# Performance work log

Hardware: AMD Instinct MI355X
Metric: run time of the kernel (lower is better)

Reference implementation:

```python
import math
import jax, jax.numpy as jnp
from jax import lax
import numpy as np

D_MODEL = 1024
BATCH = 16
SEQ = 4096
DEPTH = 4


DA_HEADS = 4
DA_QK_DIM = 64
DA_V_DIM = 2 * DA_QK_DIM
DA_WIDTH = DA_HEADS * DA_V_DIM
Q_BLOCK = 128
HG_HEADS = 4
HG_K = 128
HG_V = 128
HG_KW = HG_HEADS * HG_K
HG_WIDTH = HG_HEADS * HG_V
HG_CHUNK = 64
SG_GROUPS = 8
SG_CHUNK = 128
SG_WIDTH = D_MODEL
SG_GROUP_DIM = SG_WIDTH // SG_GROUPS
REL_BUCKETS = 32
REL_MAX_DIST = 128
D_FF = -(-8 * D_MODEL // (3 * 256)) * 256
N_EVEN = (DEPTH + 1) // 2
N_ODD = DEPTH // 2
EVEN_SPLITS = (DA_WIDTH, DA_WIDTH, DA_WIDTH, HG_KW, HG_KW, HG_KW, HG_WIDTH, HG_WIDTH)
EVEN_IN = sum(EVEN_SPLITS)
ODD_IN = 2 * SG_WIDTH
EPS = 1e-6


def rms_norm(x, gain):
    xf = x.astype(jnp.float32)
    y = xf * lax.rsqrt(jnp.mean(xf * xf, axis=-1, keepdims=True) + EPS)
    return (y * gain.astype(jnp.float32)).astype(x.dtype)


def rel_bucket(rel):
    half = REL_BUCKETS // 2
    max_exact = half // 2
    ret = jnp.where(rel > 0, half, 0)
    n = jnp.abs(rel)
    nf = jnp.maximum(n, 1).astype(jnp.float32)
    large = max_exact + (jnp.log(nf / max_exact) / math.log(REL_MAX_DIST / max_exact)
                         * (half - max_exact)).astype(jnp.int32)
    large = jnp.minimum(large, half - 1)
    return ret + jnp.where(n < max_exact, n, large)


def diff_attention(q, k, v, lam, rel_bias):
    b, s, h, _ = q.shape
    n_blk = s // Q_BLOCK
    q = q * (DA_QK_DIM ** -0.5)
    q_blocks = q.reshape(b, n_blk, Q_BLOCK, h, 2 * DA_QK_DIM).transpose(1, 0, 3, 2, 4)
    k = k.transpose(0, 2, 1, 3)
    k1, k2 = k[..., :DA_QK_DIM], k[..., DA_QK_DIM:]
    v = v.transpose(0, 2, 1, 3)
    k_pos = jnp.arange(s, dtype=jnp.int32)

    def one_block(args):
        qb, blk = args
        q_pos = blk * Q_BLOCK + jnp.arange(Q_BLOCK, dtype=jnp.int32)
        bias = rel_bias[rel_bucket(k_pos[None, :] - q_pos[:, None])]
        bias = bias.astype(jnp.float32).transpose(2, 0, 1)[None]
        s1 = jnp.einsum('bhqd,bhkd->bhqk', qb[..., :DA_QK_DIM], k1).astype(jnp.float32) + bias
        s2 = jnp.einsum('bhqd,bhkd->bhqk', qb[..., DA_QK_DIM:], k2).astype(jnp.float32) + bias
        p = jax.nn.softmax(s1, axis=-1) - lam * jax.nn.softmax(s2, axis=-1)
        return jnp.einsum('bhqk,bhkd->bhqd', p.astype(v.dtype), v)

    o = lax.map(one_block, (q_blocks, jnp.arange(n_blk, dtype=jnp.int32)))
    return o.transpose(1, 0, 3, 2, 4).reshape(b, s, h, DA_V_DIM)


def forget_gate(z, lb):
    z = z.astype(jnp.float32)
    lb = lb.reshape(HG_HEADS, HG_K)
    log_f = jnp.logaddexp(jnp.log(lb), jnp.log1p(-lb) + jax.nn.log_sigmoid(z))
    k = (1.0 - lb) * jax.nn.sigmoid(-z)
    return log_f, k


def chunk_gla(q, k, v, log_f):
    b, s, h, dk = q.shape
    dv = v.shape[-1]
    n = s // HG_CHUNK

    def to_chunks(t):
        return t.reshape(b, n, HG_CHUNK, h, t.shape[-1]).transpose(1, 0, 3, 2, 4)

    qc, kc, vc, lc = to_chunks(q), to_chunks(k), to_chunks(v), to_chunks(log_f)
    mask = jnp.tril(jnp.ones((HG_CHUNK, HG_CHUNK), dtype=bool))[:, :, None]

    def step(state, inp):
        q_, k_, v_, l_ = inp
        cum = jnp.cumsum(l_, axis=-2)
        o_inter = jnp.einsum('bhck,bhkv->bhcv', q_ * jnp.exp(cum), state)
        diff = cum[..., :, None, :] - cum[..., None, :, :]
        decay = jnp.exp(jnp.where(mask, diff, -jnp.inf))
        att = jnp.einsum('bhik,bhjk,bhijk->bhij', q_, k_, decay)
        o = o_inter + jnp.einsum('bhij,bhjv->bhiv', att, v_)
        last = cum[..., -1:, :]
        state = (jnp.exp(last[..., 0, :])[..., None] * state
                 + jnp.einsum('bhck,bhcv->bhkv', k_ * jnp.exp(last - cum), v_))
        return state, o

    s0 = jnp.zeros((b, h, dk, dv), jnp.float32)
    _, o = lax.scan(step, s0, (qc, kc, vc, lc))
    return o.transpose(1, 0, 3, 2, 4).reshape(b, s, h, dv)


def hgrn2_bidir(q, z_fwd, z_bwd, i, lb_fwd, lb_bwd):
    lf_f, k_f = forget_gate(z_fwd, lb_fwd)
    lf_b, k_b = forget_gate(z_bwd, lb_bwd)
    flip = lambda t: jnp.flip(t, axis=1)
    qf = q.astype(jnp.float32)
    vf = i.astype(jnp.float32)
    q2 = jnp.concatenate([qf, flip(qf)], axis=2)
    k2 = jnp.concatenate([k_f, flip(k_b)], axis=2)
    l2 = jnp.concatenate([lf_f, flip(lf_b)], axis=2)
    v2 = jnp.concatenate([vf, flip(vf)], axis=2)
    o2 = chunk_gla(q2, k2, v2, l2)
    return o2[:, :, :HG_HEADS] + flip(o2[:, :, HG_HEADS:])


def even_mixer(h, w_in, w_out, lam, lambda_init, subln, rel_bias, lb_fwd, lb_bwd, hg_norm):
    b, s, _ = h.shape
    da_q, da_k, da_v, hg_q, hg_zf, hg_zb, hg_i, hg_g = jnp.split(
        h @ w_in, np.cumsum(EVEN_SPLITS)[:-1].tolist(), axis=-1)
    o_a = diff_attention(da_q.reshape(b, s, DA_HEADS, 2 * DA_QK_DIM),
                         da_k.reshape(b, s, DA_HEADS, 2 * DA_QK_DIM),
                         da_v.reshape(b, s, DA_HEADS, DA_V_DIM), lam, rel_bias)
    o_a = (rms_norm(o_a, subln) * (1.0 - lambda_init)).reshape(b, s, DA_WIDTH)
    heads = lambda t, d: t.reshape(b, s, HG_HEADS, d)
    o_b = hgrn2_bidir(jax.nn.silu(heads(hg_q, HG_K)), heads(hg_zf, HG_K), heads(hg_zb, HG_K),
                      heads(hg_i, HG_V), lb_fwd, lb_bwd).astype(h.dtype)
    o_b = (rms_norm(o_b, hg_norm) * jax.nn.silu(heads(hg_g, HG_V))).reshape(b, s, HG_WIDTH)
    return jnp.concatenate([o_a, o_b], axis=-1) @ w_out


def odd_mixer(h, w_in, sg_norm, sg_w, sg_b, w_out):
    b, s, _ = h.shape
    u, v = jnp.split(jax.nn.gelu(h @ w_in, approximate=False), 2, axis=-1)
    v = rms_norm(v, sg_norm)
    n = s // SG_CHUNK
    v = v.reshape(b, n, SG_CHUNK, SG_GROUPS, SG_GROUP_DIM)
    v = jnp.einsum('gpq,bnqgc->bnpgc', sg_w, v) + sg_b.T[None, None, :, :, None]
    return (u * v.reshape(b, s, SG_WIDTH)) @ w_out


def swiglu(h, w_in, w_out):
    gate, up = jnp.split(h @ w_in, 2, axis=-1)
    return (jax.nn.silu(gate) * up) @ w_out


def setup_inputs(seed: int = 0) -> dict:
    key = jax.random.key(seed)
    ks = jax.random.split(key, 22)

    def nrm(k, shape, scale):
        return jax.random.normal(k, shape, jnp.float32) * scale

    return {
        'x': nrm(ks[0], (BATCH, SEQ, D_MODEL), 1.0),
        'rel_bias': nrm(ks[1], (REL_BUCKETS, DA_HEADS), 0.5),
        'norm_mix': 1.0 + nrm(ks[2], (DEPTH, D_MODEL), 0.02),
        'norm_ffn': 1.0 + nrm(ks[3], (DEPTH, D_MODEL), 0.02),
        'norm_final': 1.0 + nrm(ks[4], (D_MODEL,), 0.02),
        'w_in_even': nrm(ks[5], (N_EVEN, D_MODEL, EVEN_IN), D_MODEL ** -0.5),
        'w_out_even': nrm(ks[6], (N_EVEN, DA_WIDTH + HG_WIDTH, D_MODEL), (DA_WIDTH + HG_WIDTH) ** -0.5),
        'lambda_q1': nrm(ks[7], (N_EVEN, DA_QK_DIM), 0.1),
        'lambda_k1': nrm(ks[8], (N_EVEN, DA_QK_DIM), 0.1),
        'lambda_q2': nrm(ks[9], (N_EVEN, DA_QK_DIM), 0.1),
        'lambda_k2': nrm(ks[10], (N_EVEN, DA_QK_DIM), 0.1),
        'da_subln': 1.0 + nrm(ks[11], (N_EVEN, DA_V_DIM), 0.02),
        'hg_lb_fwd': nrm(ks[12], (N_EVEN, HG_KW), 0.1),
        'hg_lb_bwd': nrm(ks[13], (N_EVEN, HG_KW), 0.1),
        'hg_norm': 1.0 + nrm(ks[14], (N_EVEN, HG_V), 0.02),
        'w_in_odd': nrm(ks[15], (N_ODD, D_MODEL, ODD_IN), D_MODEL ** -0.5),
        'sg_norm': 1.0 + nrm(ks[16], (N_ODD, SG_WIDTH), 0.02),
        'sg_w': nrm(ks[17], (N_ODD, SG_GROUPS, SG_CHUNK, SG_CHUNK), SG_CHUNK ** -0.5),
        'sg_b': 1.0 + nrm(ks[18], (N_ODD, SG_GROUPS, SG_CHUNK), 0.1),
        'w_out_odd': nrm(ks[19], (N_ODD, SG_WIDTH, D_MODEL), SG_WIDTH ** -0.5),
        'w_ffn_in': nrm(ks[20], (DEPTH, D_MODEL, 2 * D_FF), D_MODEL ** -0.5),
        'w_ffn_out': nrm(ks[21], (DEPTH, D_FF, D_MODEL), D_FF ** -0.5),
    }


def reference(x, rel_bias, norm_mix, norm_ffn, norm_final, w_in_even, w_out_even,
              lambda_q1, lambda_k1, lambda_q2, lambda_k2, da_subln, hg_lb_fwd, hg_lb_bwd, hg_norm,
              w_in_odd, sg_norm, sg_w, sg_b, w_out_odd, w_ffn_in, w_ffn_out):
    f32 = jnp.float32
    lb_f = jnp.cumsum(jax.nn.softmax(hg_lb_fwd.astype(f32), axis=0), axis=0)
    lb_f = lb_f - lb_f[:1]
    lb_b = jnp.cumsum(jax.nn.softmax(hg_lb_bwd.astype(f32), axis=0), axis=0)
    lb_b = lb_b - lb_b[:1]
    h = x
    for l in range(DEPTH):
        hn = rms_norm(h, norm_mix[l])
        if l % 2 == 0:
            e = l // 2
            lambda_init = 0.8 - 0.6 * math.exp(-0.3 * l)
            lam = (jnp.exp(jnp.sum(lambda_q1[e].astype(f32) * lambda_k1[e].astype(f32)))
                   - jnp.exp(jnp.sum(lambda_q2[e].astype(f32) * lambda_k2[e].astype(f32))) + lambda_init)
            h = h + even_mixer(hn, w_in_even[e], w_out_even[e], lam, lambda_init, da_subln[e], rel_bias,
                               lb_f[e], lb_b[e], hg_norm[e])
        else:
            o = l // 2
            h = h + odd_mixer(hn, w_in_odd[o], sg_norm[o], sg_w[o], sg_b[o], w_out_odd[o])
        h = h + swiglu(rms_norm(h, norm_ffn[l]), w_ffn_in[l], w_ffn_out[l])
    return rms_norm(h, norm_final)
```

## Files before the change

kernel.hip:

```cpp
#include <hip/hip_runtime.h>
#include <hip/hip_cooperative_groups.h>
#include <cstdio>
#include <cstdint>
namespace cg = cooperative_groups;
namespace pg8 {
#define PG8_LAS __attribute__((address_space(3)))
typedef unsigned short bf16_t;
typedef short bf16x8 __attribute__((ext_vector_type(8)));
typedef float f32x4 __attribute__((ext_vector_type(4)));
typedef unsigned u32x4 __attribute__((ext_vector_type(4)));
constexpr int BM = 256, BK = 64, HALF = 128, HTB = HALF * BK * 2  , STAGE_BYTES = 8 * HTB, NXCD = 8, WGM = 8;

__host__ __device__ __forceinline__ int lds_byte(int r, int c) { const int st = (r >> 4) * 2 + (c >> 5), rr = r & 15, cc = c & 31, ob = rr * 64 + cc * 2; return st * 1024 + (ob ^ (((ob >> 9) & 1) << 5)); }
__host__ __device__ __forceinline__ void stage_rc(int b, int& R, int& C) { const int st = b / 1024, sb = b % 1024, swz = sb ^ (((sb >> 9) & 1) << 5); R = (st >> 1) * 16 + swz / 64; C = (st & 1) * 32 + (swz % 64) / 2; }
__host__ __device__ __forceinline__ int perm32(int rho) { const int n = rho >> 4, i = rho & 15; return 8 * (i >> 2) + 4 * n + (i & 3); }

struct Unit { int pm, pn; };
struct Gemm { const bf16_t* A; const bf16_t* Bt; int M, N, K; };

struct StaticOrder {
    int nM, nN, nwg, G, c;
    __host__ __device__ void init(int M, int N, int G_, int c_) { nM = M / BM; nN = N / BM; nwg = nM * nN; G = G_; c = c_; }
    __host__ __device__ bool next(int i, Unit& u) const {
        const long L = (long)i * G + c; if (L >= nwg) return false;
// ... 26 lines not shown
    const int k0 = 2 * fq, k1 = 2 * fq + 1, base = u.pm * BM + wr * 64 + fr;
    p.v0 = *(const __attribute__((address_space(1))) unsigned long long*)(ss + base + (k0 >> 2) * HALF + (k0 & 3) * 16);
    p.v1 = *(const __attribute__((address_space(1))) unsigned long long*)(ss + base + (k1 >> 2) * HALF + (k1 & 3) * 16);
}
__device__ __forceinline__ void rstd8(float (&r)[8], const PreSS& p, int fr) {
    const float a = __builtin_amdgcn_rsqf(ss2f(p.v0) * (1.0f / 1024.0f) + RMS_EPS), b = __builtin_amdgcn_rsqf(ss2f(p.v1) * (1.0f / 1024.0f) + RMS_EPS);
#pragma unroll
    for (int k = 0; k < 8; ++k) r[k] = __shfl((k & 1) ? b : a, fr + 16 * (k >> 1));
}
__device__ __forceinline__ float silu1(float v) { return v * __builtin_amdgcn_rcpf(1.0f + __builtin_amdgcn_exp2f(-1.4426950408889634f * v)); }
__device__ __forceinline__ f32x4 silu4(f32x4 v) { return (f32x4){silu1(v[0]), silu1(v[1]), silu1(v[2]), silu1(v[3])}; }
__device__ __forceinline__ u32x4 pack8(f32x4 v0, f32x4 v1) { u32x4 w; w.x = cvt_pk_bf16(v0[0], v0[1]); w.y = cvt_pk_bf16(v0[2], v0[3]); w.z = cvt_pk_bf16(v1[0], v1[1]); w.w = cvt_pk_bf16(v1[2], v1[3]); return w; }

struct EpiEvenIn {
    static constexpr bool PERM = true, AFTER_DRAIN = false;
    bf16_t* O; const unsigned long long* ss;
    typedef PreSS Pre;
    __device__ __forceinline__ void prefetch(Pre& p, const Unit& u, int wr, int fr, int fq) const { prefetch_ss(p, ss, u, wr, fr, fq); }
    __device__ __forceinline__ void operator()(const f32x4 (&acc)[2][2][4][2], const Unit& u, int wr, int wc, int fr, int fq, const Pre& pre) const {
        const int row0 = u.pm * BM + wr * 64 + fr, col0 = u.pn * BM + wc * 32 + 8 * fq;
        float rs8[8]; rstd8(rs8, pre, fr);
        const bool act = (u.pn == 6) || (u.pn == 7) || (u.pn == 14) || (u.pn == 15);
        const float sc = (u.pn < 2) ? 0.125f : 1.0f;
#pragma unroll
        for (int ai = 0; ai < 2; ++ai)
#pragma unroll
            for (int m = 0; m < 4; ++m) { const int row = row0 + ai * HALF + m * 16; const float r = rs8[ai * 4 + m] * sc;
                bf16_t* rowp = O + (size_t)row * 4096 + col0;
#pragma unroll
                for (int bj = 0; bj < 2; ++bj) { f32x4 v0 = acc[ai][bj][m][0] * r, v1 = acc[ai][bj][m][1] * r;
                    if (act) { v0 = silu4(v0); v1 = silu4(v1); }
                    *(u32x4*)(rowp + bj * HALF) = pack8(v0, v1); } }
    }
};
struct EpiOddIn {
    static constexpr bool PERM = true, AFTER_DRAIN = false;
// ... 192 lines not shown
typedef unsigned short bf16;
typedef unsigned u32x4 __attribute__((ext_vector_type(4)));
typedef unsigned u32x2 __attribute__((ext_vector_type(2)));
typedef float f32x4 __attribute__((ext_vector_type(4)));
typedef float f32x2 __attribute__((ext_vector_type(2)));
typedef float f32x8 __attribute__((ext_vector_type(8)));
typedef float f32x16 __attribute__((ext_vector_type(16)));
typedef short bf16x8 __attribute__((ext_vector_type(8)));
typedef short s16x4 __attribute__((ext_vector_type(4)));
#define LAS __attribute__((address_space(3)))
#define GAS __attribute__((address_space(1)))

constexpr size_t MiB = 1u << 20;
constexpr size_t WS_SS = 0;
constexpr size_t WS_BAR = 6 * MiB;
constexpr size_t WS_W = 8 * MiB;
constexpr size_t W_INE = 0, W_OUTE = W_INE + 2ull * 4096 * 1024, W_INO = W_OUTE + 2ull * 1024 * 1024, W_OUTO = W_INO + 2ull * 2048 * 1024,
                 W_FIN = W_OUTO + 2ull * 1024 * 1024, W_FOUT = W_FIN + 4ull * 5632 * 1024, W_SGW = W_FOUT + 4ull * 1024 * 2816, W_END = W_SGW + 2ull * 8 * 128 * 128;
static_assert(WS_W + W_END * 2 <= 108 * MiB, "weights");
constexpr size_t WS_ASCR = 108 * MiB;
constexpr size_t WS_HB = 140 * MiB;
constexpr size_t WS_MIX = 268 * MiB;
constexpr size_t WS_BIG = 396 * MiB;
constexpr size_t WS_END = 908 * MiB;
constexpr int LDS_BYTES = 147456;

struct Params {
    const float* x; const float* rel_bias; const float* norm_mix; const float* norm_ffn; const float* norm_final; const float* w_in_even; const float* w_out_even;
    const float* lq1; const float* lk1; const float* lq2; const float* lk2; const float* da_subln; const float* lb_fwd; const float* lb_bwd; const float* hg_norm;
    const float* w_in_odd; const float* sg_norm; const float* sg_w; const float* sg_b; const float* w_out_odd; const float* w_ffn_in; const float* w_ffn_out;
// ... 24 lines not shown
    if (ffn_perm) { r0 = (n0 < DFF) ? ((n0 >> 7) * 256 + (n0 & 127)) : (((n0 - DFF) >> 7) * 256 + 128 + ((n0 - DFF) & 127)); }
    const int c = lane & 7;
#pragma unroll
    for (int j = 0; j < 4; ++j) { const int n = (lane >> 3) + 8 * j; const LAS float* s = scr + (8 * c) * 33 + n;
        u32x4 o; o.x = cvtpk(s[0 * 33], s[1 * 33]); o.y = cvtpk(s[2 * 33], s[3 * 33]); o.z = cvtpk(s[4 * 33], s[5 * 33]); o.w = cvtpk(s[6 * 33], s[7 * 33]);
        *(u32x4*)(WT + (size_t)(r0 + n) * K + k0 + 8 * c) = o; }
    asm volatile("s_waitcnt lgkmcnt(0)" ::: "memory");
}

__device__ __forceinline__ void prologue_phase(const Params& p, LAS unsigned char* lds) {
    int tid_ = threadIdx.x; asm volatile("" : "+v"(tid_));
    const int tid = tid_, lane = tid & 63, wave = tid >> 6;
    const int gw = blockIdx.x * 8 + wave, NGW = gridDim.x * 8;
    const int gt = blockIdx.x * 512 + tid, NGT = gridDim.x * 512;
    { f32x4* z = (f32x4*)(p.ws + WS_SS); for (int i = T / 2 + gt; i < 11 * T / 2; i += NGT) z[i] = (f32x4){0.f, 0.f, 0.f, 0.f}; }
    bf16* WB = (bf16*)(p.ws + WS_W);
    LAS float* scr = (LAS float*)(lds + wave * 16384);
    constexpr int I_INE = 16 * 128, I_OUT = 16 * 32, I_INO = 16 * 64, I_FIN = 16 * 176, I_FOUT = 44 * 32;
    constexpr int NITEMS = 2 * I_INE + 2 * I_OUT + 2 * I_INO + 2 * I_OUT + 4 * I_FIN + 4 * I_FOUT;
    for (int it = gw; it < NITEMS; it += NGW) {
        int r = it;
        if (r < 2 * I_INE) { const int e = r / I_INE; transpose_item(p.w_in_even + (size_t)e * 1024 * 4096, 1024, 4096, WB + W_INE + (size_t)e * 4096 * 1024, p.norm_mix + (2 * e) * 1024, 0, scr, r % I_INE, lane); continue; } r -= 2 * I_INE;
        if (r < 2 * I_OUT) { const int e = r / I_OUT; transpose_item(p.w_out_even + (size_t)e * 1024 * 1024, 1024, 1024, WB + W_OUTE + (size_t)e * 1024 * 1024, nullptr, 0, scr, r % I_OUT, lane); continue; } r -= 2 * I_OUT;
        if (r < 2 * I_INO) { const int e = r / I_INO; transpose_item(p.w_in_odd + (size_t)e * 1024 * 2048, 1024, 2048, WB + W_INO + (size_t)e * 2048 * 1024, p.norm_mix + (2 * e + 1) * 1024, 0, scr, r % I_INO, lane); continue; } r -= 2 * I_INO;
        if (r < 2 * I_OUT) { const int e = r / I_OUT; transpose_item(p.w_out_odd + (size_t)e * 1024 * 1024, 1024, 1024, WB + W_OUTO + (size_t)e * 1024 * 1024, nullptr, 0, scr, r % I_OUT, lane); continue; } r -= 2 * I_OUT;
        if (r < 4 * I_FIN) { const int l = r / I_FIN; transpose_item(p.w_ffn_in + (size_t)l * 1024 * 5632, 1024, 5632, WB + W_FIN + (size_t)l * 5632 * 1024, p.norm_ffn + l * 1024, 1, scr, r % I_FIN, lane); continue; } r -= 4 * I_FIN;
        { const int l = r / I_FOUT; transpose_item(p.w_ffn_out + (size_t)l * 2816 * 1024, 2816, 1024, WB + W_FOUT + (size_t)l * 1024 * 2816, nullptr, 0, scr, r % I_FOUT, lane); }
    }
    { const f32x4* s = (const f32x4*)p.sg_w; u32x2* d = (u32x2*)(WB + W_SGW);
      for (int i = gt; i < 2 * 8 * 128 * 128 / 4; i += NGT) { const f32x4 v = s[i]; u32x2 o; o.x = cvtpk(v[0], v[1]); o.y = cvtpk(v[2], v[3]); d[i] = o; } }
// ... 38 lines not shown
                *(f32x4*)(p.out + (size_t)m * 1024 + c) = v0 * r * g0[j]; *(f32x4*)(p.out + (size_t)m * 1024 + c + 4) = v1 * r * g1[j]; } } } }
}

namespace att {
constexpr int KVBLK = 64, LDK = 4096;
constexpr int SHM_V = 64 * 128 * 2, SHM_K = 64 * 64 * 2;
constexpr int OFF_V = 0, OFF_K = 3 * SHM_V, OFF_WS = OFF_K + 3 * SHM_K, OFF_TB = OFF_WS + 8 * 64 * 4, OFF_OST = OFF_TB + 1552, OST_PITCH = 272, OFF_END = OFF_OST + 8 * 32 * OST_PITCH;
constexpr float LOG2E = 1.4426950408889634f;
constexpr float C1 = LOG2E;
constexpr float THR2 = 8.0f * LOG2E;
#define KSWZ64(row, colB) ((row) * 128 + ((colB) ^ ((((row) >> 1) & 7) << 4)))
#define SBAR() __builtin_amdgcn_sched_barrier(0)
__device__ __forceinline__ int crow(int r, int hi) { return (r & 3) + 8 * (r >> 2) + 4 * hi; }

__device__ __forceinline__ void partialSM(f32x16& p0, f32x16& p1, float& m_reg, float& mn, float& alpha, int kt0, int qpos, int qw, int hi, const float* tb2, float cL, float cR) {
  const int rel_hi = kt0 + 63 - qw, rel_lo = kt0 - (qw + 31);
  if (rel_hi <= -91 || rel_lo >= 91) {
    const float c = (rel_hi <= -91) ? cL : cR;
    float pmax = p0[0];
#pragma unroll
    for (int r = 1; r < 16; ++r) pmax = fmaxf(pmax, p0[r]);
#pragma unroll
    for (int r = 0; r < 16; ++r) pmax = fmaxf(pmax, p1[r]);
    pmax = fmaf(pmax, C1, c);
    { auto rr = __builtin_amdgcn_permlane32_swap(__float_as_uint(pmax), __float_as_uint(pmax), false, false);
      pmax = fmaxf(__uint_as_float(rr[0]), __uint_as_float(rr[1])); }
    if (__builtin_expect(__all(pmax - m_reg <= THR2), 1)) { mn = m_reg; alpha = 1.f; }
    else { mn = fmaxf(m_reg, pmax); alpha = __builtin_amdgcn_exp2f(m_reg - mn); m_reg = mn; }
    const float cm = c - mn;
#pragma unroll
    for (int r = 0; r < 16; ++r) { p0[r] = fmaf(p0[r], C1, cm); p1[r] = fmaf(p1[r], C1, cm); }
#pragma unroll
    for (int r = 0; r < 16; ++r) p0[r] = __builtin_amdgcn_exp2f(p0[r]);
    return;
  }
  {
    const float* tp = tb2 + (kt0 - qpos + 192 + 4 * hi);
#pragma unroll
    for (int r4 = 0; r4 < 4; ++r4) {
      float ta[4], tb[4];
#pragma unroll
      for (int i = 0; i < 4; ++i) { ta[i] = tp[8 * r4 + i]; tb[i] = tp[32 + 8 * r4 + i]; }
#pragma unroll
      for (int i = 0; i < 4; ++i) { p0[4 * r4 + i] = fmaf(p0[4 * r4 + i], C1, ta[i]); p1[4 * r4 + i] = fmaf(p1[4 * r4 + i], C1, tb[i]); }
      asm volatile("" ::: "memory");
    }
  }
  float pmax = p0[0];
#pragma unroll
  for (int r = 1; r < 16; ++r) pmax = fmaxf(pmax, p0[r]);
#pragma unroll
  for (int r = 0; r < 16; ++r) pmax = fmaxf(pmax, p1[r]);
  { auto rr = __builtin_amdgcn_permlane32_swap(__float_as_uint(pmax), __float_as_uint(pmax), false, false);
    pmax = fmaxf(__uint_as_float(rr[0]), __uint_as_float(rr[1])); }
  if (__builtin_expect(__all(pmax - m_reg <= THR2), 1)) { mn = m_reg; alpha = 1.f; }
  else { mn = fmaxf(m_reg, pmax); alpha = __builtin_amdgcn_exp2f(m_reg - mn); m_reg = mn; }
#pragma unroll
  for (int r = 0; r < 16; ++r) { p0[r] = p0[r] - mn; p1[r] = p1[r] - mn; }
#pragma unroll
  for (int r = 0; r < 16; ++r) p0[r] = __builtin_amdgcn_exp2f(p0[r]);
}
__device__ __forceinline__ void finishSM(f32x16& p0, f32x16& p1, float alpha, float& l_reg, bf16x8& pa0, bf16x8& pa1, bf16x8& pa2, bf16x8& pa3) {
#pragma unroll
  for (int r = 0; r < 16; ++r) p1[r] = __builtin_amdgcn_exp2f(p1[r]);
  float ps = 0;
#pragma unroll
  for (int r = 0; r < 16; ++r) ps += p0[r];
#pragma unroll
  for (int r = 0; r < 16; ++r) ps += p1[r];
  { auto rr = __builtin_amdgcn_permlane32_swap(__float_as_uint(ps), __float_as_uint(ps), false, false);
    ps = __uint_as_float(rr[0]) + __uint_as_float(rr[1]); }
  l_reg = l_reg * alpha + ps;
#define PK4(P, BASE, OUT) do { unsigned a0 = cvtpk(P[BASE + 0], P[BASE + 1]), a1 = cvtpk(P[BASE + 2], P[BASE + 3]);   \
// ... 24 lines not shown
template <int D0> __device__ __forceinline__ void pv_one(f32x16& od, int vb, bf16x8 pa0, bf16x8 pa1, bf16x8 pa2, bf16x8 pa3) {
  const s16x4 l0 = tr_read<v_rd_off(D0, 0, 0)>(vb), h0 = tr_read<v_rd_off(D0, 0, 1)>(vb), l1 = tr_read<v_rd_off(D0, 1, 0)>(vb), h1 = tr_read<v_rd_off(D0, 1, 1)>(vb);
  const s16x4 l2 = tr_read<v_rd_off(D0, 2, 0)>(vb), h2 = tr_read<v_rd_off(D0, 2, 1)>(vb), l3 = tr_read<v_rd_off(D0, 3, 0)>(vb), h3 = tr_read<v_rd_off(D0, 3, 1)>(vb);
  asm volatile("s_waitcnt lgkmcnt(0)" ::: "memory"); SBAR();
#define PK(L, H) (bf16x8){L[0], L[1], L[2], L[3], H[0], H[1], H[2], H[3]}
  od = __builtin_amdgcn_mfma_f32_32x32x16_bf16(pa0, PK(l0, h0), od, 0, 0, 0);
  od = __builtin_amdgcn_mfma_f32_32x32x16_bf16(pa1, PK(l1, h1), od, 0, 0, 0);
  od = __builtin_amdgcn_mfma_f32_32x32x16_bf16(pa2, PK(l2, h2), od, 0, 0, 0);
  od = __builtin_amdgcn_mfma_f32_32x32x16_bf16(pa3, PK(l3, h3), od, 0, 0, 0);
#undef PK
}
__device__ __forceinline__ void pv_d0(f32x16* o, int vb, bf16x8 pa0, bf16x8 pa1, bf16x8 pa2, bf16x8 pa3) {
  pv_one<0>(o[0], vb, pa0, pa1, pa2, pa3); pv_one<1>(o[1], vb, pa0, pa1, pa2, pa3); pv_one<2>(o[2], vb, pa0, pa1, pa2, pa3); pv_one<3>(o[3], vb, pa0, pa1, pa2, pa3);
}

template <bool GRPB> __device__ __forceinline__ void attn_pass(const int pass, float* __restrict__ scr, bf16* __restrict__ mixrow, const float lam, const float* __restrict__ gsub, const float one_m_li,
                                          const bf16* __restrict__ Qb, const bf16* __restrict__ Kh, const bf16* __restrict__ Vh, int q0seq, char* lds, const float* tb2) {
  int tid_ = threadIdx.x; asm volatile("" : "+v"(tid_));
  const int tid = tid_, wid = tid >> 6, lane = tid & 63, r32 = lane & 31, hi = lane >> 5;
  char* V_lds = lds + OFF_V; char* K_lds = lds + OFF_K;
  float* ws = (float*)(lds + OFF_WS) + wid * 64; float* li_l = ws; float* al_l = ws + 32; char* ost = lds + OFF_OST + wid * (32 * OST_PITCH);
  const float cL = __uint_as_float(__builtin_amdgcn_readfirstlane(__float_as_uint(tb2[0]))), cR = __uint_as_float(__builtin_amdgcn_readfirstlane(__float_as_uint(tb2[384])));
  const int qw = __builtin_amdgcn_readfirstlane(q0seq + wid * 32), qpos = qw + r32;
  float m_reg = -1e30f, l_reg = 0; bf16x8 qr[4]; f32x16 o[4];
#pragma unroll
  for (int d = 0; d < 4; ++d) o[d] = f32x16{};
  const bf16* Qw = Qb + (long)(wid * 32 + r32) * LDK + hi * 8;
#pragma unroll
  for (int d0 = 0; d0 < 4; ++d0) qr[d0] = *(const GAS bf16x8*)(Qw + d0 * 16);
  const int sr = tid >> 4, sc = (tid & 15) * 8, vst0 = v_st(sr, sc), vst1 = v_st(32 + sr, sc);
  const int kr = tid >> 3, kc = (tid & 7) * 8, kst = KSWZ64(kr, kc * 2);
  const int vb0 = (int)(uintptr_t)V_lds + v_rd_base(lane);
  struct { bf16x8 vs0, vs1, ks0; } sr_[2];
#define SLOAD(i, k0) do { sr_[i].vs0 = *(const GAS bf16x8*)(&Vh[(long)((k0) + sr) * LDK + sc]); sr_[i].vs1 = *(const GAS bf16x8*)(&Vh[(long)((k0) + 32 + sr) * LDK + sc]); \
    sr_[i].ks0 = *(const GAS bf16x8*)(&Kh[(long)((k0) + kr) * LDK + kc]); } while (0)
#define SWRITE(b, i) do { *(bf16x8*)(V_lds + (b) * SHM_V + vst0) = sr_[i].vs0; *(bf16x8*)(V_lds + (b) * SHM_V + vst1) = sr_[i].vs1; \
    *(bf16x8*)(K_lds + (b) * SHM_K + kst) = sr_[i].ks0; } while (0)
#define SWAIT() asm volatile("s_waitcnt vmcnt(3)" ::: "memory")
#define RESC(a) do { if (__any((a) < 1.f)) { if (hi == 0) al_l[r32] = (a); asm volatile("s_waitcnt lgkmcnt(0)" ::: "memory"); \
    _Pragma("unroll") for (int d = 0; d < 4; ++d) _Pragma("unroll") for (int r = 0; r < 16; ++r) o[d][r] *= al_l[crow(r, hi)]; } } while (0)
  f32x16 pA0, pA1, pB0, pB1; float mnA, mnB, alA, alB; bf16x8 pa0, pa1, pa2, pa3; constexpr int NT = SEQ / KVBLK;
  __syncthreads();
  SLOAD(0, 0); SLOAD(1, KVBLK); asm volatile("s_waitcnt vmcnt(0)" ::: "memory"); SWRITE(0, 0); SWRITE(1, 1);
  SLOAD(0, 2 * KVBLK); asm volatile("s_waitcnt vmcnt(0)" ::: "memory"); SWRITE(2, 0); __syncthreads();
// ... 9 lines not shown
    __syncthreads(); SWRITE(bm1, 0);
    RESC(alB);
    { const int tmp = bm1; bm1 = b0; b0 = bp1; bp1 = tmp; }
    HSTEP(pA0, pA1, mnA, alA, pB0, pB1, alB, (t + 1) * KVBLK, if (t + 3 < NT) SLOAD(0, (t + 3) * KVBLK));
    __syncthreads(); if (t + 3 < NT) SWRITE(bm1, 0);
    RESC(alA);
    { const int tmp = bm1; bm1 = b0; b0 = bp1; bp1 = tmp; }
  }
#undef HSTEP
  SBAR(); qkt(pB0, pB1, K_lds + b0 * SHM_K, qr, r32, hi);
  finishSM(pA0, pA1, alA, l_reg, pa0, pa1, pa2, pa3); SBAR();
  pv_d0(o, vb0 + bm1 * SHM_V, pa0, pa1, pa2, pa3); partialSM(pB0, pB1, m_reg, mnB, alB, (NT - 1) * KVBLK, qpos, qw, hi, tb2, cL, cR);
  RESC(alB);
  finishSM(pB0, pB1, alB, l_reg, pa0, pa1, pa2, pa3); SBAR();
  pv_d0(o, vb0 + b0 * SHM_V, pa0, pa1, pa2, pa3);
  if (hi == 0) li_l[r32] = l_reg; asm volatile("s_waitcnt lgkmcnt(0)" ::: "memory");
  GAS f32x4* scr4 = (GAS f32x4*)(scr + (size_t)tid * 64);
  if (pass == 0) {
#pragma unroll
    for (int r4 = 0; r4 < 4; ++r4) { const f32x4 lv = *(const f32x4*)(li_l + 8 * r4 + 4 * hi);
      const f32x4 rl = (f32x4){__builtin_amdgcn_rcpf(lv[0]), __builtin_amdgcn_rcpf(lv[1]), __builtin_amdgcn_rcpf(lv[2]), __builtin_amdgcn_rcpf(lv[3])};
#pragma unroll
      for (int d0 = 0; d0 < 4; ++d0) scr4[d0 * 4 + r4] = (f32x4){o[d0][4 * r4 + 0] * rl[0], o[d0][4 * r4 + 1] * rl[1], o[d0][4 * r4 + 2] * rl[2], o[d0][4 * r4 + 3] * rl[3]}; }
  } else {
    float g[4];
#pragma unroll
    for (int d0 = 0; d0 < 4; ++d0) g[d0] = gsub[d0 * 32 + r32] * one_m_li;
#pragma unroll
    for (int r4 = 0; r4 < 4; ++r4) { const f32x4 lv = *(const f32x4*)(li_l + 8 * r4 + 4 * hi);
      f32x4 av[4];
#pragma unroll
      for (int d0 = 0; d0 < 4; ++d0) av[d0] = scr4[d0 * 4 + r4];
#pragma unroll
      for (int i = 0; i < 4; ++i) { const float rl = __builtin_amdgcn_rcpf(lv[i]) * lam; float dv[4]; float sq = 0.f;
#pragma unroll
        for (int d0 = 0; d0 < 4; ++d0) { dv[d0] = av[d0][i] - rl * o[d0][4 * r4 + i]; sq += dv[d0] * dv[d0]; }
        sq += __shfl_xor(sq, 1); sq += __shfl_xor(sq, 2); sq += __shfl_xor(sq, 4); sq += __shfl_xor(sq, 8); sq += __shfl_xor(sq, 16);
        const float rs = __builtin_amdgcn_rsqf(sq * (1.0f / 128.0f) + EPS);
        unsigned short* orow = (unsigned short*)(ost + (8 * r4 + 4 * hi + i) * OST_PITCH) + r32;
#pragma unroll
        for (int d0 = 0; d0 < 4; ++d0) orow[d0 * 32] = (unsigned short)(cvtpk(dv[d0] * rs * g[d0], 0.f) & 0xffffu); } }
    asm volatile("s_waitcnt lgkmcnt(0)" ::: "memory");
    { const int rr = lane >> 4, c16 = lane & 15; char* gdst = (char*)(mixrow + (size_t)(wid * 32 + rr) * 1024) + c16 * 16;
#pragma unroll
      for (int j = 0; j < 8; ++j) { const u32x4 w = *(const u32x4*)(ost + (4 * j + rr) * OST_PITCH + c16 * 16); *(GAS u32x4*)(gdst + (size_t)j * 8192) = w; } }
  }
#undef SLOAD
#undef SWRITE
#undef SWAIT
#undef RESC
}

__device__ __forceinline__ int rel_bucket(int rel) {
  const int ret = rel > 0 ? 16 : 0; const int n = rel < 0 ? -rel : rel;
  if (n < 8) return ret + n;
  int large = 2 + (31 - __clz(n * n)); if (large > 15) large = 15;
  return ret + large;
}

__device__ __forceinline__ void attn_phase(const Params& p, int e, char* lds) {
  int tid_ = threadIdx.x; asm volatile("" : "+v"(tid_));
  const int tid = tid_, wid = tid >> 6, lane = tid & 63, r32 = lane & 31, hi = lane >> 5;
  const bf16* big = (const bf16*)(p.ws + WS_BIG); bf16* mix = (bf16*)(p.ws + WS_MIX);
  float* scr = (float*)(p.ws + WS_ASCR) + (size_t)blockIdx.x * 32768;
  float* tb2 = (float*)(lds + OFF_TB);
  float lam, one_m_li;
  { const float a = p.lq1[e * 64 + lane] * p.lk1[e * 64 + lane], b = p.lq2[e * 64 + lane] * p.lk2[e * 64 + lane];
    const float s1 = wave_sum(a), s2 = wave_sum(b); const float li = 0.8f - 0.6f * __expf(-0.3f * (float)(2 * e));
    lam = __uint_as_float(__builtin_amdgcn_readfirstlane(__float_as_uint(__expf(s1) - __expf(s2) + li))); one_m_li = 1.0f - li; }
  int cur_h = -1;
  const bool xmap = (gridDim.x == 256);
  const int nrounds = xmap ? 4 : (BATCH * 4 * 16 + (int)gridDim.x - 1) / (int)gridDim.x;
  for (int k = 0; k < nrounds; ++k) {
    const int u = xmap ? ((((k * 16) + ((int)(blockIdx.x & 7) * 2) + (int)(blockIdx.x >> 7)) << 4) | (int)((blockIdx.x >> 3) & 15)) : ((int)blockIdx.x + k * (int)gridDim.x);
    if (u >= BATCH * 4 * 16) break;
    const int qb = u & 15, h = (u >> 4) & 3, b = u >> 6;
    if (h != cur_h) { __syncthreads(); for (int d = tid; d < 385; d += 512) tb2[d] = p.rel_bias[rel_bucket(d - 192) * 4 + h] * LOG2E; cur_h = h; __syncthreads(); }
    const long row0 = (long)b * SEQ + qb * 256;
    if (__builtin_amdgcn_readfirstlane(wid) & 1) {
      attn_pass<true>(0, scr, mix + (size_t)row0 * 1024 + h * 128, lam, p.da_subln + e * 128, one_m_li,
                big + row0 * LDK + h * 128, big + (long)b * SEQ * LDK + 512 + h * 128, big + (long)b * SEQ * LDK + 1024 + h * 128, qb * 256, lds, tb2);
      attn_pass<true>(1, scr, mix + (size_t)row0 * 1024 + h * 128, lam, p.da_subln + e * 128, one_m_li,
                big + row0 * LDK + h * 128 + 64, big + (long)b * SEQ * LDK + 512 + h * 128 + 64, big + (long)b * SEQ * LDK + 1024 + h * 128, qb * 256, lds, tb2);
    } else {
      attn_pass<false>(0, scr, mix + (size_t)row0 * 1024 + h * 128, lam, p.da_subln + e * 128, one_m_li,
                big + row0 * LDK + h * 128, big + (long)b * SEQ * LDK + 512 + h * 128, big + (long)b * SEQ * LDK + 1024 + h * 128, qb * 256, lds, tb2);
      attn_pass<false>(1, scr, mix + (size_t)row0 * 1024 + h * 128, lam, p.da_subln + e * 128, one_m_li,
                big + row0 * LDK + h * 128 + 64, big + (long)b * SEQ * LDK + 512 + h * 128 + 64, big + (long)b * SEQ * LDK + 1024 + h * 128, qb * 256, lds, tb2);
    }
  }
}
}

namespace hg {
constexpr int TB = 32;
constexpr int OFF_F = 0, OFF_Q = 16384, OFF_V = 32768, OFF_OP = 40960, OFF_END = 40960 + 65536;
__device__ __forceinline__ void hgrn_phase(const Params& p, int e, char* lds) {
  int tid_ = threadIdx.x; asm volatile("" : "+v"(tid_));
  const int tid = tid_, wave = tid >> 6, lane = tid & 63;
  const bf16* big = (const bf16*)(p.ws + WS_BIG);
  bf16* ohg = (bf16*)(p.ws + WS_HB);
  float* F = (float*)(lds + OFF_F); float* Q = (float*)(lds + OFF_Q); float* Vv = (float*)(lds + OFF_V); float* OP = (float*)(lds + OFF_OP);
// ... 518 lines not shown
    __syncthreads();
    const XcdBarrier xbar = xcd_barrier_post((unsigned*)(pin.ws + WS_BAR), bst);
    for (int ph = pin.ph_lo; ph < pin.ph_hi; ++ph) {
        Params p = pin;
        { unsigned long long w = (unsigned long long)pin.ws, o = (unsigned long long)pin.out; asm volatile("" : "+s"(w), "+s"(o)); p.ws = (unsigned char*)w; p.out = (float*)o; }
        unsigned char* ws = p.ws;
        bf16* WB = (bf16*)(ws + WS_W);
        bf16* hb = (bf16*)(ws + WS_HB); bf16* mix = (bf16*)(ws + WS_MIX); bf16* big = (bf16*)(ws + WS_BIG);
        unsigned long long* SS = (unsigned long long*)(ws + WS_SS);
        if (ph == 0) prologue_phase(p, lds);
        else if (ph == 23) final_phase(p);
        else {
            const int li = (ph - 1) / 11, r = (ph - 1) % 11;
            const int l = (r < 6) ? 2 * li : 2 * li + 1;
            if (r == 0) { pg8::Gemm g{hb, WB + W_INE + (size_t)li * 4096 * 1024, T, 4096, 1024}; pg8::StaticOrder S; S.init(T, 4096, G, c);
                pg8::EpiEvenIn E{big, SS + (size_t)(2 * l) * T}; pg8::gemm_phase<pg8::EpiEvenIn, pg8::StaticOrder, true, true>(lds, g, S, E); }
            else if (r == 1) { hg3::hgrn_phase(p, li, (char*)lds_raw); att::attn_phase(p, li, (char*)lds_raw); }
            else if (r == 2) { hg::hgpost_phase(p, li); }
            else if (r == 3 || r == 8) { const bf16* Wt = (r == 3) ? WB + W_OUTE + (size_t)li * 1024 * 1024 : WB + W_OUTO + (size_t)li * 1024 * 1024;
                pg8::Gemm g{mix, Wt, T, 1024, 1024}; pg8::StaticOrder S; S.init(T, 1024, G, c);
                pg8::EpiRes E{hb, SS + (size_t)(2 * l + 1) * T}; pg8::gemm_phase<pg8::EpiRes, pg8::StaticOrder, true, true>(lds, g, S, E); }
            else if (r == 4 || r == 9) { pg8::Gemm g{hb, WB + W_FIN + (size_t)l * 5632 * 1024, T, 5632, 1024}; pg8::StaticOrder S; S.init(T, 5632, G, c);
                pg8::EpiFfnIn E{big, SS + (size_t)(2 * l + 1) * T}; pg8::gemm_phase<pg8::EpiFfnIn, pg8::StaticOrder, true, true>(lds, g, S, E); }
            else if (r == 5 || r == 10) { pg8::Gemm g{big, WB + W_FOUT + (size_t)l * 1024 * 2816, T, 1024, 2816}; pg8::StaticOrder S; S.init(T, 1024, G, c);
                pg8::EpiRes E{hb, SS + (size_t)(2 * l + 2) * T}; pg8::gemm_phase<pg8::EpiRes, pg8::StaticOrder, true, true>(lds, g, S, E); }
            else if (r == 6) { pg8::Gemm g{hb, WB + W_INO + (size_t)li * 2048 * 1024, T, 2048, 1024}; pg8::StaticOrder S; S.init(T, 2048, G, c);
                pg8::EpiOddIn E{big, SS + (size_t)(2 * l) * T, SS + (size_t)(9 + li) * T}; pg8::gemm_phase<pg8::EpiOddIn, pg8::StaticOrder, true, true>(lds, g, S, E); }
            else if (r == 7) { sgu::sgu_phase(p, li, (char*)lds_raw); }
        }
        if (ph + 1 < pin.ph_hi) { if (ph == 0) cg::this_grid().sync(); else xcd_barrier(xbar); }
    }
// ... 34 lines not shown
```

Before: 9.924 ms.

## Use a fixed per-row softmax max bound from key norms instead of online max

The input-projection GEMM epilogue now computes, per batch and head, the maximum squared key norm and records it with atomicMax into a small workspace buffer. The attention pass uses a Cauchy-Schwarz bound (query norm times max key norm plus the largest relative bias) as a fixed softmax offset. This removes the per-tile running-max reduction, permlane swap and rescale checks from the inner loop. In exchange the GEMM epilogue gets extra reductions and atomics, and the loose bound risks underflow when the true scores sit well below it.

```diff
diff --git a/kernel.hip b/kernel.hip
--- a/kernel.hip
+++ b/kernel.hip
@@ -64,12 +64,27 @@
 
 struct EpiEvenIn {
     static constexpr bool PERM = true, AFTER_DRAIN = false;
-    bf16_t* O; const unsigned long long* ss;
+    bf16_t* O; const unsigned long long* ss; unsigned* kmx;
     typedef PreSS Pre;
     __device__ __forceinline__ void prefetch(Pre& p, const Unit& u, int wr, int fr, int fq) const { prefetch_ss(p, ss, u, wr, fr, fq); }
     __device__ __forceinline__ void operator()(const f32x4 (&acc)[2][2][4][2], const Unit& u, int wr, int wc, int fr, int fq, const Pre& pre) const {
         const int row0 = u.pm * BM + wr * 64 + fr, col0 = u.pn * BM + wc * 32 + 8 * fq;
         float rs8[8]; rstd8(rs8, pre, fr);
+        if (u.pn == 2 || u.pn == 3) {
+            float mx0 = 0.f, mx1 = 0.f;
+#pragma unroll
+            for (int ai = 0; ai < 2; ++ai)
+#pragma unroll
+                for (int m = 0; m < 4; ++m) { const float r = rs8[ai * 4 + m];
+#pragma unroll
+                    for (int bj = 0; bj < 2; ++bj) { const f32x4 a = acc[ai][bj][m][0] * r, b = acc[ai][bj][m][1] * r;
+                        float s = (a[0] * a[0] + a[1] * a[1]) + (a[2] * a[2] + a[3] * a[3]) + (b[0] * b[0] + b[1] * b[1]) + (b[2] * b[2] + b[3] * b[3]);
+                        s += __shfl_xor(s, 16); s += __shfl_xor(s, 32);
+                        if (bj == 0) mx0 = fmaxf(mx0, s); else mx1 = fmaxf(mx1, s); } }
+#pragma unroll
+            for (int o = 1; o < 16; o <<= 1) { mx0 = fmaxf(mx0, __shfl_xor(mx0, o)); mx1 = fmaxf(mx1, __shfl_xor(mx1, o)); }
+            if (fr == 0 && fq == 0) { unsigned* kp = kmx + (u.pm >> 4) * 8 + (u.pn - 2) * 4 + (wc >> 1);
+                atomicMax(kp, __float_as_uint(mx0)); atomicMax(kp + 2, __float_as_uint(mx1)); } }
         const bool act = (u.pn == 6) || (u.pn == 7) || (u.pn == 14) || (u.pn == 15);
         const float sc = (u.pn < 2) ? 0.125f : 1.0f;
 #pragma unroll
@@ -292,6 +307,7 @@
 constexpr size_t MiB = 1u << 20;
 constexpr size_t WS_SS = 0;
 constexpr size_t WS_BAR = 6 * MiB;
+constexpr size_t WS_KMX = 7 * MiB;
 constexpr size_t WS_W = 8 * MiB;
 constexpr size_t W_INE = 0, W_OUTE = W_INE + 2ull * 4096 * 1024, W_INO = W_OUTE + 2ull * 1024 * 1024, W_OUTO = W_INO + 2ull * 2048 * 1024,
                  W_FIN = W_OUTO + 2ull * 1024 * 1024, W_FOUT = W_FIN + 4ull * 5632 * 1024, W_SGW = W_FOUT + 4ull * 1024 * 2816, W_END = W_SGW + 2ull * 8 * 128 * 128;
@@ -346,6 +362,7 @@
     const int gw = blockIdx.x * 8 + wave, NGW = gridDim.x * 8;
     const int gt = blockIdx.x * 512 + tid, NGT = gridDim.x * 512;
     { f32x4* z = (f32x4*)(p.ws + WS_SS); for (int i = T / 2 + gt; i < 11 * T / 2; i += NGT) z[i] = (f32x4){0.f, 0.f, 0.f, 0.f}; }
+    if (gt < 256) ((unsigned*)(p.ws + WS_KMX))[gt] = 0u;
     bf16* WB = (bf16*)(p.ws + WS_W);
     LAS float* scr = (LAS float*)(lds + wave * 16384);
     constexpr int I_INE = 16 * 128, I_OUT = 16 * 32, I_INO = 16 * 64, I_FIN = 16 * 176, I_FOUT = 44 * 32;
@@ -414,49 +431,24 @@
 __device__ __forceinline__ int crow(int r, int hi) { return (r & 3) + 8 * (r >> 2) + 4 * hi; }
 
 __device__ __forceinline__ void partialSM(f32x16& p0, f32x16& p1, float& m_reg, float& mn, float& alpha, int kt0, int qpos, int qw, int hi, const float* tb2, float cL, float cR) {
+  mn = m_reg; alpha = 1.f;
   const int rel_hi = kt0 + 63 - qw, rel_lo = kt0 - (qw + 31);
   if (rel_hi <= -91 || rel_lo >= 91) {
-    const float c = (rel_hi <= -91) ? cL : cR;
-    float pmax = p0[0];
-#pragma unroll
-    for (int r = 1; r < 16; ++r) pmax = fmaxf(pmax, p0[r]);
-#pragma unroll
-    for (int r = 0; r < 16; ++r) pmax = fmaxf(pmax, p1[r]);
-    pmax = fmaf(pmax, C1, c);
-    { auto rr = __builtin_amdgcn_permlane32_swap(__float_as_uint(pmax), __float_as_uint(pmax), false, false);
-      pmax = fmaxf(__uint_as_float(rr[0]), __uint_as_float(rr[1])); }
-    if (__builtin_expect(__all(pmax - m_reg <= THR2), 1)) { mn = m_reg; alpha = 1.f; }
-    else { mn = fmaxf(m_reg, pmax); alpha = __builtin_amdgcn_exp2f(m_reg - mn); m_reg = mn; }
-    const float cm = c - mn;
+    const float cm = ((rel_hi <= -91) ? cL : cR) - m_reg;
 #pragma unroll
     for (int r = 0; r < 16; ++r) { p0[r] = fmaf(p0[r], C1, cm); p1[r] = fmaf(p1[r], C1, cm); }
-#pragma unroll
-    for (int r = 0; r < 16; ++r) p0[r] = __builtin_amdgcn_exp2f(p0[r]);
-    return;
-  }
-  {
+  } else {
     const float* tp = tb2 + (kt0 - qpos + 192 + 4 * hi);
 #pragma unroll
     for (int r4 = 0; r4 < 4; ++r4) {
       float ta[4], tb[4];
 #pragma unroll
-      for (int i = 0; i < 4; ++i) { ta[i] = tp[8 * r4 + i]; tb[i] = tp[32 + 8 * r4 + i]; }
+      for (int i = 0; i < 4; ++i) { ta[i] = tp[8 * r4 + i] - m_reg; tb[i] = tp[32 + 8 * r4 + i] - m_reg; }
 #pragma unroll
       for (int i = 0; i < 4; ++i) { p0[4 * r4 + i] = fmaf(p0[4 * r4 + i], C1, ta[i]); p1[4 * r4 + i] = fmaf(p1[4 * r4 + i], C1, tb[i]); }
       asm volatile("" ::: "memory");
     }
   }
-  float pmax = p0[0];
-#pragma unroll
-  for (int r = 1; r < 16; ++r) pmax = fmaxf(pmax, p0[r]);
-#pragma unroll
-  for (int r = 0; r < 16; ++r) pmax = fmaxf(pmax, p1[r]);
-  { auto rr = __builtin_amdgcn_permlane32_swap(__float_as_uint(pmax), __float_as_uint(pmax), false, false);
-    pmax = fmaxf(__uint_as_float(rr[0]), __uint_as_float(rr[1])); }
-  if (__builtin_expect(__all(pmax - m_reg <= THR2), 1)) { mn = m_reg; alpha = 1.f; }
-  else { mn = fmaxf(m_reg, pmax); alpha = __builtin_amdgcn_exp2f(m_reg - mn); m_reg = mn; }
-#pragma unroll
-  for (int r = 0; r < 16; ++r) { p0[r] = p0[r] - mn; p1[r] = p1[r] - mn; }
 #pragma unroll
   for (int r = 0; r < 16; ++r) p0[r] = __builtin_amdgcn_exp2f(p0[r]);
 }
@@ -511,7 +503,7 @@
   pv_one<0>(o[0], vb, pa0, pa1, pa2, pa3); pv_one<1>(o[1], vb, pa0, pa1, pa2, pa3); pv_one<2>(o[2], vb, pa0, pa1, pa2, pa3); pv_one<3>(o[3], vb, pa0, pa1, pa2, pa3);
 }
 
-template <bool GRPB> __device__ __forceinline__ void attn_pass(const int pass, float* __restrict__ scr, bf16* __restrict__ mixrow, const float lam, const float* __restrict__ gsub, const float one_m_li,
+template <bool GRPB> __device__ __forceinline__ void attn_pass(const float mbK, const float bmax2, const int pass, float* __restrict__ scr, bf16* __restrict__ mixrow, const float lam, const float* __restrict__ gsub, const float one_m_li,
                                           const bf16* __restrict__ Qb, const bf16* __restrict__ Kh, const bf16* __restrict__ Vh, int q0seq, char* lds, const float* tb2) {
   int tid_ = threadIdx.x; asm volatile("" : "+v"(tid_));
   const int tid = tid_, wid = tid >> 6, lane = tid & 63, r32 = lane & 31, hi = lane >> 5;
@@ -519,12 +511,19 @@
   float* ws = (float*)(lds + OFF_WS) + wid * 64; float* li_l = ws; float* al_l = ws + 32; char* ost = lds + OFF_OST + wid * (32 * OST_PITCH);
   const float cL = __uint_as_float(__builtin_amdgcn_readfirstlane(__float_as_uint(tb2[0]))), cR = __uint_as_float(__builtin_amdgcn_readfirstlane(__float_as_uint(tb2[384])));
   const int qw = __builtin_amdgcn_readfirstlane(q0seq + wid * 32), qpos = qw + r32;
-  float m_reg = -1e30f, l_reg = 0; bf16x8 qr[4]; f32x16 o[4];
+  float m_reg, l_reg = 0; bf16x8 qr[4]; f32x16 o[4];
 #pragma unroll
   for (int d = 0; d < 4; ++d) o[d] = f32x16{};
   const bf16* Qw = Qb + (long)(wid * 32 + r32) * LDK + hi * 8;
 #pragma unroll
   for (int d0 = 0; d0 < 4; ++d0) qr[d0] = *(const GAS bf16x8*)(Qw + d0 * 16);
+  { float qs = 0.f;
+#pragma unroll
+    for (int d0 = 0; d0 < 4; ++d0)
+#pragma unroll
+      for (int j = 0; j < 8; ++j) { const float v = bf2f((unsigned short)qr[d0][j]); qs = fmaf(v, v, qs); }
+    { auto rr = __builtin_amdgcn_permlane32_swap(__float_as_uint(qs), __float_as_uint(qs), false, false); qs = __uint_as_float(rr[0]) + __uint_as_float(rr[1]); }
+    m_reg = __builtin_sqrtf(qs) * mbK + bmax2 + 0.25f; }
   const int sr = tid >> 4, sc = (tid & 15) * 8, vst0 = v_st(sr, sc), vst1 = v_st(32 + sr, sc);
   const int kr = tid >> 3, kc = (tid & 7) * 8, kst = KSWZ64(kr, kc * 2);
   const int vb0 = (int)(uintptr_t)V_lds + v_rd_base(lane);
@@ -564,36 +563,39 @@
   RESC(alB);
   finishSM(pB0, pB1, alB, l_reg, pa0, pa1, pa2, pa3); SBAR();
   pv_d0(o, vb0 + b0 * SHM_V, pa0, pa1, pa2, pa3);
-  if (hi == 0) li_l[r32] = l_reg; asm volatile("s_waitcnt lgkmcnt(0)" ::: "memory");
+  int te_ = threadIdx.x; asm volatile("" : "+v"(te_));
+  float* li_e = (float*)(lds + OFF_WS) + (te_ >> 6) * 64; char* ost_e = lds + OFF_OST + (te_ >> 6) * (32 * OST_PITCH);
+  if (hi == 0) li_e[r32] = l_reg; asm volatile("s_waitcnt lgkmcnt(0)" ::: "memory");
   GAS f32x4* scr4 = (GAS f32x4*)(scr + (size_t)tid * 64);
   if (pass == 0) {
 #pragma unroll
-    for (int r4 = 0; r4 < 4; ++r4) { const f32x4 lv = *(const f32x4*)(li_l + 8 * r4 + 4 * hi);
+    for (int r4 = 0; r4 < 4; ++r4) { const f32x4 lv = *(const f32x4*)(li_e + 8 * r4 + 4 * hi);
       const f32x4 rl = (f32x4){__builtin_amdgcn_rcpf(lv[0]), __builtin_amdgcn_rcpf(lv[1]), __builtin_amdgcn_rcpf(lv[2]), __builtin_amdgcn_rcpf(lv[3])};
 #pragma unroll
       for (int d0 = 0; d0 < 4; ++d0) scr4[d0 * 4 + r4] = (f32x4){o[d0][4 * r4 + 0] * rl[0], o[d0][4 * r4 + 1] * rl[1], o[d0][4 * r4 + 2] * rl[2], o[d0][4 * r4 + 3] * rl[3]}; }
   } else {
     float g[4];
-#pragma unroll
-    for (int d0 = 0; d0 < 4; ++d0) g[d0] = gsub[d0 * 32 + r32] * one_m_li;
-#pragma unroll
-    for (int r4 = 0; r4 < 4; ++r4) { const f32x4 lv = *(const f32x4*)(li_l + 8 * r4 + 4 * hi);
+    const float lam_ = *(const float*)(lds + 147328), oml_ = *(const float*)(lds + 147332);
+#pragma unroll
+    for (int d0 = 0; d0 < 4; ++d0) g[d0] = gsub[d0 * 32 + r32] * oml_;
+#pragma unroll
+    for (int r4 = 0; r4 < 4; ++r4) { const f32x4 lv = *(const f32x4*)(li_e + 8 * r4 + 4 * hi);
       f32x4 av[4];
 #pragma unroll
       for (int d0 = 0; d0 < 4; ++d0) av[d0] = scr4[d0 * 4 + r4];
 #pragma unroll
-      for (int i = 0; i < 4; ++i) { const float rl = __builtin_amdgcn_rcpf(lv[i]) * lam; float dv[4]; float sq = 0.f;
+      for (int i = 0; i < 4; ++i) { const float rl = __builtin_amdgcn_rcpf(lv[i]) * lam_; float dv[4]; float sq = 0.f;
 #pragma unroll
         for (int d0 = 0; d0 < 4; ++d0) { dv[d0] = av[d0][i] - rl * o[d0][4 * r4 + i]; sq += dv[d0] * dv[d0]; }
         sq += __shfl_xor(sq, 1); sq += __shfl_xor(sq, 2); sq += __shfl_xor(sq, 4); sq += __shfl_xor(sq, 8); sq += __shfl_xor(sq, 16);
         const float rs = __builtin_amdgcn_rsqf(sq * (1.0f / 128.0f) + EPS);
-        unsigned short* orow = (unsigned short*)(ost + (8 * r4 + 4 * hi + i) * OST_PITCH) + r32;
+        unsigned short* orow = (unsigned short*)(ost_e + (8 * r4 + 4 * hi + i) * OST_PITCH) + r32;
 #pragma unroll
         for (int d0 = 0; d0 < 4; ++d0) orow[d0 * 32] = (unsigned short)(cvtpk(dv[d0] * rs * g[d0], 0.f) & 0xffffu); } }
     asm volatile("s_waitcnt lgkmcnt(0)" ::: "memory");
     { const int rr = lane >> 4, c16 = lane & 15; char* gdst = (char*)(mixrow + (size_t)(wid * 32 + rr) * 1024) + c16 * 16;
 #pragma unroll
-      for (int j = 0; j < 8; ++j) { const u32x4 w = *(const u32x4*)(ost + (4 * j + rr) * OST_PITCH + c16 * 16); *(GAS u32x4*)(gdst + (size_t)j * 8192) = w; } }
+      for (int j = 0; j < 8; ++j) { const u32x4 w = *(const u32x4*)(ost_e + (4 * j + rr) * OST_PITCH + c16 * 16); *(GAS u32x4*)(gdst + (size_t)j * 8192) = w; } }
   }
 #undef SLOAD
 #undef SWRITE
@@ -609,15 +611,16 @@
 }
 
 __device__ __forceinline__ void attn_phase(const Params& p, int e, char* lds) {
-  int tid_ = threadIdx.x; asm volatile("" : "+v"(tid_));
-  const int tid = tid_, wid = tid >> 6, lane = tid & 63, r32 = lane & 31, hi = lane >> 5;
+  const int tid = threadIdx.x,
+      wid = tid >> 6, lane = tid & 63, r32 = lane & 31, hi = lane >> 5;
   const bf16* big = (const bf16*)(p.ws + WS_BIG); bf16* mix = (bf16*)(p.ws + WS_MIX);
   float* scr = (float*)(p.ws + WS_ASCR) + (size_t)blockIdx.x * 32768;
   float* tb2 = (float*)(lds + OFF_TB);
   float lam, one_m_li;
   { const float a = p.lq1[e * 64 + lane] * p.lk1[e * 64 + lane], b = p.lq2[e * 64 + lane] * p.lk2[e * 64 + lane];
     const float s1 = wave_sum(a), s2 = wave_sum(b); const float li = 0.8f - 0.6f * __expf(-0.3f * (float)(2 * e));
-    lam = __uint_as_float(__builtin_amdgcn_readfirstlane(__float_as_uint(__expf(s1) - __expf(s2) + li))); one_m_li = 1.0f - li; }
+    lam = __uint_as_float(__builtin_amdgcn_readfirstlane(__float_as_uint(__expf(s1) - __expf(s2) + li))); one_m_li = __uint_as_float(__builtin_amdgcn_readfirstlane(__float_as_uint(1.0f - li))); }
+  if (tid == 0) { *(float*)(lds + 147328) = lam; *(float*)(lds + 147332) = one_m_li; }
   int cur_h = -1;
   const bool xmap = (gridDim.x == 256);
   const int nrounds = xmap ? 4 : (BATCH * 4 * 16 + (int)gridDim.x - 1) / (int)gridDim.x;
@@ -625,17 +628,25 @@
     const int u = xmap ? ((((k * 16) + ((int)(blockIdx.x & 7) * 2) + (int)(blockIdx.x >> 7)) << 4) | (int)((blockIdx.x >> 3) & 15)) : ((int)blockIdx.x + k * (int)gridDim.x);
     if (u >= BATCH * 4 * 16) break;
     const int qb = u & 15, h = (u >> 4) & 3, b = u >> 6;
-    if (h != cur_h) { __syncthreads(); for (int d = tid; d < 385; d += 512) tb2[d] = p.rel_bias[rel_bucket(d - 192) * 4 + h] * LOG2E; cur_h = h; __syncthreads(); }
+    if (h != cur_h) { int tf_ = threadIdx.x; asm volatile("" : "+v"(tf_));
+      __syncthreads(); for (int d = tf_; d < 385; d += 512) tb2[d] = p.rel_bias[rel_bucket(d - 192) * 4 + h] * LOG2E; cur_h = h; __syncthreads(); }
     const long row0 = (long)b * SEQ + qb * 256;
+    float bmax2 = -1e30f;
+#pragma unroll 4
+    for (int bk = 0; bk < 32; ++bk) bmax2 = fmaxf(bmax2, p.rel_bias[bk * 4 + h] * LOG2E);
+    const unsigned* kmx = (const unsigned*)(p.ws + WS_KMX) + e * 128 + b * 8 + h * 2;
+    const float mbK0 = __uint_as_float(__builtin_amdgcn_readfirstlane(__float_as_uint(C1 * 1.01f * __builtin_sqrtf(2.0f * __uint_as_float(kmx[0])))));
+    const float mbK1 = __uint_as_float(__builtin_amdgcn_readfirstlane(__float_as_uint(C1 * 1.01f * __builtin_sqrtf(2.0f * __uint_as_float(kmx[1])))));
+    bmax2 = __uint_as_float(__builtin_amdgcn_readfirstlane(__float_as_uint(bmax2)));
     if (__builtin_amdgcn_readfirstlane(wid) & 1) {
-      attn_pass<true>(0, scr, mix + (size_t)row0 * 1024 + h * 128, lam, p.da_subln + e * 128, one_m_li,
+      attn_pass<true>(mbK0, bmax2, 0, scr, mix + (size_t)row0 * 1024 + h * 128, lam, p.da_subln + e * 128, one_m_li,
                 big + row0 * LDK + h * 128, big + (long)b * SEQ * LDK + 512 + h * 128, big + (long)b * SEQ * LDK + 1024 + h * 128, qb * 256, lds, tb2);
-      attn_pass<true>(1, scr, mix + (size_t)row0 * 1024 + h * 128, lam, p.da_subln + e * 128, one_m_li,
+      attn_pass<true>(mbK1, bmax2, 1, scr, mix + (size_t)row0 * 1024 + h * 128, lam, p.da_subln + e * 128, one_m_li,
                 big + row0 * LDK + h * 128 + 64, big + (long)b * SEQ * LDK + 512 + h * 128 + 64, big + (long)b * SEQ * LDK + 1024 + h * 128, qb * 256, lds, tb2);
     } else {
-      attn_pass<false>(0, scr, mix + (size_t)row0 * 1024 + h * 128, lam, p.da_subln + e * 128, one_m_li,
+      attn_pass<false>(mbK0, bmax2, 0, scr, mix + (size_t)row0 * 1024 + h * 128, lam, p.da_subln + e * 128, one_m_li,
                 big + row0 * LDK + h * 128, big + (long)b * SEQ * LDK + 512 + h * 128, big + (long)b * SEQ * LDK + 1024 + h * 128, qb * 256, lds, tb2);
-      attn_pass<false>(1, scr, mix + (size_t)row0 * 1024 + h * 128, lam, p.da_subln + e * 128, one_m_li,
+      attn_pass<false>(mbK1, bmax2, 1, scr, mix + (size_t)row0 * 1024 + h * 128, lam, p.da_subln + e * 128, one_m_li,
                 big + row0 * LDK + h * 128 + 64, big + (long)b * SEQ * LDK + 512 + h * 128 + 64, big + (long)b * SEQ * LDK + 1024 + h * 128, qb * 256, lds, tb2);
     }
   }
@@ -1184,7 +1195,7 @@
             const int li = (ph - 1) / 11, r = (ph - 1) % 11;
             const int l = (r < 6) ? 2 * li : 2 * li + 1;
             if (r == 0) { pg8::Gemm g{hb, WB + W_INE + (size_t)li * 4096 * 1024, T, 4096, 1024}; pg8::StaticOrder S; S.init(T, 4096, G, c);
-                pg8::EpiEvenIn E{big, SS + (size_t)(2 * l) * T}; pg8::gemm_phase<pg8::EpiEvenIn, pg8::StaticOrder, true, true>(lds, g, S, E); }
+                pg8::EpiEvenIn E{big, SS + (size_t)(2 * l) * T, (unsigned*)(ws + WS_KMX) + li * 128}; pg8::gemm_phase<pg8::EpiEvenIn, pg8::StaticOrder, true, true>(lds, g, S, E); }
             else if (r == 1) { hg3::hgrn_phase(p, li, (char*)lds_raw); att::attn_phase(p, li, (char*)lds_raw); }
             else if (r == 2) { hg::hgpost_phase(p, li); }
             else if (r == 3 || r == 8) { const bf16* Wt = (r == 3) ? WB + W_OUTE + (size_t)li * 1024 * 1024 : WB + W_OUTO + (size_t)li * 1024 * 1024;
```

After: 9.918 ms. No clear change (-0.1%).
